# Performance work log

Hardware: AMD Instinct MI355X
Metric: run time of the kernel (lower is better)

## Reference

```python
"""Hybrid chunk-causal streaming-encoder layer (post-norm DeepNorm, parallel gated branches).

Inputs:  x (BATCH, SEQ, D_MODEL) float32, mem (BATCH, N_MEM, D_MODEL) float32, plus
         per-layer parameters (leading DEPTH axis) and one shared relative-bias table.
Output:  (BATCH, SEQ, D_MODEL).

Per layer, one combined input projection of the layer input feeds three parallel branches:
  A) S5 diagonal complex state-space layer (groups of 16 channels share one 64-dim state),
     associative scan over positions, Re(C.state) + D*u, GELU + GLU, times SiLU gate.
  B) differential attention (4 heads, two softmax maps, learned lambda, per-head RMSNorm),
     block-causal chunk mask, shared T5 relative-position bias, times SiLU gate.
  C) cross-attention (4 heads) into 256 memory tokens, times SiLU gate.
Each branch is projected to D_MODEL, branches are merged by per-channel sigmoid gates of the
input, one output projection, then x <- LayerNorm(alpha * x + out).
"""
import math
import jax, jax.numpy as jnp
from jax import lax

D_MODEL = 1024
BATCH = 8
SEQ = 4096
DEPTH = 1

CHUNK = 64
N_MEM = 256
Q_BLOCK = 128
SSM_WIDTH = D_MODEL // 2
SSM_GROUP = 16
SSM_GROUPS = SSM_WIDTH // SSM_GROUP
SSM_STATE = 64
DT_MIN = 1e-3
DT_MAX = 1e-1
DIFF_HEADS = 4
DIFF_HEAD_DIM = D_MODEL // 16
DIFF_QK = 2 * DIFF_HEADS * DIFF_HEAD_DIM
DIFF_V = DIFF_HEADS * 2 * DIFF_HEAD_DIM
MEM_HEADS = 4
MEM_HEAD_DIM = D_MODEL // 8
MEM_WIDTH = MEM_HEADS * MEM_HEAD_DIM
N_BRANCH = 3
REL_BUCKETS = 32
REL_MAX_DIST = 128
LN_EPS = 1e-5
RMS_EPS = 1e-5
NEG_INF = -1e30
DEEPNORM_ALPHA = (2.0 * DEPTH) ** 0.25
DEEPNORM_BETA = (8.0 * DEPTH) ** -0.25
SPLITS = [SSM_WIDTH, SSM_WIDTH, DIFF_QK, DIFF_QK, DIFF_V, DIFF_V, MEM_WIDTH, MEM_WIDTH, N_BRANCH * D_MODEL]
D_IN = SSM_WIDTH * 2 + DIFF_QK * 2 + DIFF_V * 2 + MEM_WIDTH * 2 + N_BRANCH * D_MODEL


def _split_points():
    pts, acc = [], 0
    for s in SPLITS[:-1]:
        acc += s
        pts.append(acc)
    return pts


def _layer_norm(h, g, b):
    hf = h.astype(jnp.float32)
    mu = jnp.mean(hf, axis=-1, keepdims=True)
    var = jnp.mean(jnp.square(hf - mu), axis=-1, keepdims=True)
    return ((hf - mu) * lax.rsqrt(var + LN_EPS) * g + b).astype(h.dtype)


def _t5_bucket(rel):
    half = REL_BUCKETS // 2
    max_exact = half // 2
    ret = jnp.where(rel > 0, half, 0)
    n = jnp.abs(rel)
    large = max_exact + (jnp.log(jnp.maximum(n, 1).astype(jnp.float32) / max_exact)
                         / math.log(REL_MAX_DIST / max_exact) * (half - max_exact)).astype(jnp.int32)
    large = jnp.minimum(large, half - 1)
    return ret + jnp.where(n < max_exact, n, large)


def _scan_op(e1, e2):
    a1, b1 = e1
    a2, b2 = e2
    return a2 * a1, a2 * b1 + b2


def _s5_branch(u, lam_re, lam_im, log_dt, b_re, b_im, c_re, c_im, d_skip, w_glu):
    bsz, seq, _ = u.shape
    uf = u.astype(jnp.float32)
    lam = lax.complex(lam_re.astype(jnp.float32), lam_im.astype(jnp.float32))
    dt = jnp.exp(log_dt.astype(jnp.float32))[:, None]
    lam_bar = jnp.exp(lam * dt)
    b = lax.complex(b_re.astype(jnp.float32), b_im.astype(jnp.float32))
    b_bar = ((lam_bar - 1.0) / lam)[..., None] * b
    ug = uf.reshape(bsz, seq, SSM_GROUPS, SSM_GROUP).astype(jnp.complex64)
    bu = jnp.einsum('bsgh,gph->bsgp', ug, b_bar)
    a = jnp.broadcast_to(lam_bar, (1, seq) + lam_bar.shape)
    _, states = lax.associative_scan(_scan_op, (a, bu), axis=1)
    c = lax.complex(c_re.astype(jnp.float32), c_im.astype(jnp.float32))
    y = jnp.real(jnp.einsum('bsgp,ghp->bsgh', states, c)).reshape(bsz, seq, SSM_WIDTH)
    y = jax.nn.gelu(y + d_skip.astype(jnp.float32) * uf)
    val, gate = jnp.split(y @ w_glu.astype(jnp.float32), 2, axis=-1)
    return (val * jax.nn.sigmoid(gate)).astype(u.dtype)


def _diff_attention(q, k, v, lambda_q1, lambda_k1, lambda_q2, lambda_k2, subln_w, rel_bias, lambda_init):
    bsz, seq, _ = q.shape
    scale = DIFF_HEAD_DIM ** -0.5
    q = q.reshape(bsz, seq, DIFF_HEADS, 2, DIFF_HEAD_DIM) * scale
    k = k.reshape(bsz, seq, DIFF_HEADS, 2, DIFF_HEAD_DIM)
    v = v.reshape(bsz, seq, DIFF_HEADS, 2 * DIFF_HEAD_DIM)
    lam = (jnp.exp(jnp.sum(lambda_q1.astype(jnp.float32) * lambda_k1.astype(jnp.float32)))
           - jnp.exp(jnp.sum(lambda_q2.astype(jnp.float32) * lambda_k2.astype(jnp.float32)))
           + lambda_init)
    dist = jnp.arange(-(seq - 1), seq)
    bias_d = rel_bias[_t5_bucket(dist)].astype(jnp.float32)
    n_blk = seq // Q_BLOCK
    qb = q.reshape(bsz, n_blk, Q_BLOCK, DIFF_HEADS, 2, DIFF_HEAD_DIM).transpose(1, 0, 2, 3, 4, 5)
    kpos = jnp.arange(seq)

    def attend(args):
        q_blk, blk = args
        qpos = blk * Q_BLOCK + jnp.arange(Q_BLOCK)
        s = jnp.einsum('bqhcd,bkhcd->bhcqk', q_blk, k).astype(jnp.float32)
        bias = bias_d[kpos[None, :] - qpos[:, None] + seq - 1]
        s = s + bias.transpose(2, 0, 1)[None, :, None]
        allowed = (kpos[None, :] // CHUNK) <= (qpos[:, None] // CHUNK)
        p = jax.nn.softmax(jnp.where(allowed, s, NEG_INF), axis=-1)
        a = p[:, :, 0] - lam * p[:, :, 1]
        return jnp.einsum('bhqk,bkhe->bqhe', a.astype(v.dtype), v)

    o = lax.map(attend, (qb, jnp.arange(n_blk)))
    o = o.transpose(1, 0, 2, 3, 4).reshape(bsz, seq, DIFF_HEADS, 2 * DIFF_HEAD_DIM).astype(jnp.float32)
    o = o * lax.rsqrt(jnp.mean(jnp.square(o), axis=-1, keepdims=True) + RMS_EPS) * subln_w
    o = o * (1.0 - lambda_init)
    return o.reshape(bsz, seq, DIFF_V)


def _memory_attention(q, mk, mv):
    bsz, seq, _ = q.shape
    n_mem = mk.shape[1]
    q = q.reshape(bsz, seq, MEM_HEADS, MEM_HEAD_DIM) * (MEM_HEAD_DIM ** -0.5)
    mk = mk.reshape(bsz, n_mem, MEM_HEADS, MEM_HEAD_DIM)
    mv = mv.reshape(bsz, n_mem, MEM_HEADS, MEM_HEAD_DIM)
    s = jnp.einsum('bshd,bmhd->bhsm', q, mk).astype(jnp.float32)
    p = jax.nn.softmax(s, axis=-1)
    o = jnp.einsum('bhsm,bmhd->bshd', p.astype(mv.dtype), mv)
    return o.reshape(bsz, seq, MEM_WIDTH)


def setup_inputs(seed: int = 0) -> dict:
    key = jax.random.key(seed)
    ks = jax.random.split(key, 32)
    nrm = jax.random.normal
    f32 = jnp.float32
    pts = _split_points()
    x = nrm(ks[0], (BATCH, SEQ, D_MODEL), f32)
    mem = nrm(ks[1], (BATCH, N_MEM, D_MODEL), f32)
    w_in = nrm(ks[2], (DEPTH, D_MODEL, D_IN), f32) * D_MODEL ** -0.5
    w_in = w_in.at[:, :, pts[3]:pts[4]].multiply(DEEPNORM_BETA)
    lam_re = -0.5 + 0.01 * nrm(ks[3], (DEPTH, SSM_GROUPS, SSM_STATE), f32)
    lam_im = (jnp.pi * jnp.arange(SSM_STATE, dtype=f32))[None, None, :] + 0.01 * nrm(ks[4], (DEPTH, SSM_GROUPS, SSM_STATE), f32)
    log_dt = jax.random.uniform(ks[5], (DEPTH, SSM_GROUPS), f32, math.log(DT_MIN), math.log(DT_MAX))
    b_re = nrm(ks[6], (DEPTH, SSM_GROUPS, SSM_STATE, SSM_GROUP), f32) * (2.0 * SSM_GROUP) ** -0.5
    b_im = nrm(ks[7], (DEPTH, SSM_GROUPS, SSM_STATE, SSM_GROUP), f32) * (2.0 * SSM_GROUP) ** -0.5
    c_re = nrm(ks[8], (DEPTH, SSM_GROUPS, SSM_GROUP, SSM_STATE), f32) * SSM_STATE ** -0.5
    c_im = nrm(ks[9], (DEPTH, SSM_GROUPS, SSM_GROUP, SSM_STATE), f32) * SSM_STATE ** -0.5
    d_skip = nrm(ks[10], (DEPTH, SSM_WIDTH), f32)
    w_glu = nrm(ks[11], (DEPTH, SSM_WIDTH, 2 * SSM_WIDTH), f32) * SSM_WIDTH ** -0.5
    lambda_q1 = 0.1 * nrm(ks[12], (DEPTH, DIFF_HEAD_DIM), f32)
    lambda_k1 = 0.1 * nrm(ks[13], (DEPTH, DIFF_HEAD_DIM), f32)
    lambda_q2 = 0.1 * nrm(ks[14], (DEPTH, DIFF_HEAD_DIM), f32)
    lambda_k2 = 0.1 * nrm(ks[15], (DEPTH, DIFF_HEAD_DIM), f32)
    subln_w = 1.0 + 0.01 * nrm(ks[16], (DEPTH, 2 * DIFF_HEAD_DIM), f32)
    rel_bias = 0.5 * nrm(ks[17], (REL_BUCKETS, DIFF_HEADS), f32)
    w_mem_kv = nrm(ks[18], (DEPTH, D_MODEL, 2 * MEM_WIDTH), f32) * D_MODEL ** -0.5
    w_mem_kv = w_mem_kv.at[:, :, MEM_WIDTH:].multiply(DEEPNORM_BETA)
    w_br_ssm = nrm(ks[19], (DEPTH, SSM_WIDTH, D_MODEL), f32) * SSM_WIDTH ** -0.5 * DEEPNORM_BETA
    w_br_diff = nrm(ks[20], (DEPTH, DIFF_V, D_MODEL), f32) * DIFF_V ** -0.5 * DEEPNORM_BETA
    w_br_mem = nrm(ks[21], (DEPTH, MEM_WIDTH, D_MODEL), f32) * MEM_WIDTH ** -0.5 * DEEPNORM_BETA
    w_out = nrm(ks[22], (DEPTH, D_MODEL, D_MODEL), f32) * D_MODEL ** -0.5 * DEEPNORM_BETA
    ln_g = 1.0 + 0.01 * nrm(ks[23], (DEPTH, D_MODEL), f32)
    ln_b = 0.01 * nrm(ks[24], (DEPTH, D_MODEL), f32)
    return {"x": x, "mem": mem, "w_in": w_in, "lam_re": lam_re, "lam_im": lam_im, "log_dt": log_dt,
            "b_re": b_re, "b_im": b_im, "c_re": c_re, "c_im": c_im, "d_skip": d_skip, "w_glu": w_glu,
            "lambda_q1": lambda_q1, "lambda_k1": lambda_k1, "lambda_q2": lambda_q2, "lambda_k2": lambda_k2,
            "subln_w": subln_w, "rel_bias": rel_bias, "w_mem_kv": w_mem_kv, "w_br_ssm": w_br_ssm,
            "w_br_diff": w_br_diff, "w_br_mem": w_br_mem, "w_out": w_out, "ln_g": ln_g, "ln_b": ln_b}


def reference(x, mem, w_in, lam_re, lam_im, log_dt, b_re, b_im, c_re, c_im, d_skip, w_glu,
              lambda_q1, lambda_k1, lambda_q2, lambda_k2, subln_w, rel_bias, w_mem_kv,
              w_br_ssm, w_br_diff, w_br_mem, w_out, ln_g, ln_b):
    bsz, seq, _ = x.shape
    pts = _split_points()
    h = x
    for layer in range(DEPTH):
        lambda_init = 0.8 - 0.6 * math.exp(-0.3 * layer)
        proj = h @ w_in[layer]
        u, z_ssm, dq, dk, dv, z_diff, mq, z_mem, gates = jnp.split(proj, pts, axis=-1)
        y_ssm = _s5_branch(u, lam_re[layer], lam_im[layer], log_dt[layer], b_re[layer], b_im[layer],
                           c_re[layer], c_im[layer], d_skip[layer], w_glu[layer])
        y_ssm = (y_ssm * jax.nn.silu(z_ssm)).astype(h.dtype)
        y_diff = _diff_attention(dq, dk, dv, lambda_q1[layer], lambda_k1[layer], lambda_q2[layer],
                                 lambda_k2[layer], subln_w[layer], rel_bias, lambda_init)
        y_diff = (y_diff * jax.nn.silu(z_diff.astype(jnp.float32))).astype(h.dtype)
        mk, mv = jnp.split(mem @ w_mem_kv[layer], 2, axis=-1)
        y_mem = (_memory_attention(mq, mk, mv) * jax.nn.silu(z_mem)).astype(h.dtype)
        g = jax.nn.sigmoid(gates.astype(jnp.float32)).reshape(bsz, seq, N_BRANCH, D_MODEL)
        merged = (g[:, :, 0] * (y_ssm @ w_br_ssm[layer])
                  + g[:, :, 1] * (y_diff @ w_br_diff[layer])
                  + g[:, :, 2] * (y_mem @ w_br_mem[layer]))
        out = merged.astype(h.dtype) @ w_out[layer]
        h = _layer_norm(DEEPNORM_ALPHA * h + out, ln_g[layer], ln_b[layer])
    return h
```

## Files before the change

### kernel.hip

```cpp
#include <hip/hip_runtime.h>
#include <hip/hip_cooperative_groups.h>
#include <cstdio>
#include <cstdint>
#include <cmath>

#ifndef REP_MASK
#define REP_MASK 0
#endif
#ifndef ONE_LAUNCH
#define ONE_LAUNCH 1
#endif
#ifndef USE_NAIVE_ATTN
#define USE_NAIVE_ATTN 0
#endif
#ifndef USE_NAIVE_S5
#define USE_NAIVE_S5 0
#endif
typedef unsigned short bf16;
typedef unsigned v4u __attribute__((ext_vector_type(4)));
typedef float f32x4 __attribute__((ext_vector_type(4)));

constexpr int NB = 8, SEQ = 4096, DM = 1024, T = NB * SEQ, DIN = 7168, NMEM = 256;
constexpr int NG = 32, NP = 64, NH16 = 16, CL = 64, NCOL = T / CL;
constexpr float LN_EPS = 1e-5f, RMS_EPS = 1e-5f, LOG2E = 1.4426950408889634f;
constexpr float ALPHA = 1.189207115002721f;
constexpr float LAMBDA_INIT = 0.2f;
constexpr float QS_DIFF = 0.125f * LOG2E, QS_MEM = 0.08838834764831845f * LOG2E;

constexpr size_t MiB = 1u << 20;
constexpr size_t WS_CTL = 0;
constexpr size_t WS_SC = 64 * 1024;
constexpr size_t WS_LP = 128 * 1024;
constexpr size_t WS_WINT = 1 * MiB, WS_WGLUT = 15 * MiB, WS_WMKVT = 16 * MiB, WS_WBRT = 18 * MiB, WS_WOUTT = 21 * MiB;
constexpr size_t WS_PROJ = 64 * MiB, SEGB = 32 * MiB;
constexpr size_t WS_UG = WS_PROJ, WS_ZS = WS_PROJ + SEGB, WS_DQ = WS_PROJ + 2 * SEGB, WS_DK = WS_PROJ + 3 * SEGB, WS_DV = WS_PROJ + 4 * SEGB,
                 WS_ZD = WS_PROJ + 5 * SEGB, WS_MQ = WS_PROJ + 6 * SEGB, WS_ZM = WS_PROJ + 7 * SEGB, WS_GT = WS_PROJ + 8 * SEGB;
constexpr size_t WS_YD = 24 * MiB;
constexpr size_t WS_YS = WS_UG;
constexpr size_t WS_MG = WS_DK;
constexpr size_t WS_END = 512 * MiB;
constexpr size_t DO_XB = 0, DO_VB = 0  , DO_YM = 32 * MiB  , DO_MEMB = 64 * MiB, DO_TGC = 68 * MiB, DO_WG = 70 * MiB, DO_GG = 78 * MiB,
                 DO_F = 87 * MiB, DO_HH = 95 * MiB, DO_MK = 103 * MiB, DO_MV = 105 * MiB;

struct Ctx {
    const float *x, *mem, *w_in, *lam_re, *lam_im, *log_dt, *b_re, *b_im, *c_re, *c_im, *d_skip, *w_glu, *lq1, *lk1, *lq2, *lk2, *subln, *rel_bias, *w_mem_kv,
        *w_br_ssm, *w_br_diff, *w_br_mem, *w_out, *ln_g, *ln_b;
    float* out; unsigned char* ws;
    int ph_lo, ph_hi, coop, pad;
};
#define WSP(T_, off) ((T_*)(c.ws + (off)))
#define DOP(T_, off) ((T_*)((unsigned char*)c.out + (off)))

__device__ __forceinline__ unsigned f2bf(float f) { unsigned u = __builtin_bit_cast(unsigned, f); return (u + 0x7fffu + ((u >> 16) & 1u)) >> 16; }
__device__ __forceinline__ float bf2f(bf16 h) { return __builtin_bit_cast(float, (unsigned)h << 16); }
__device__ __forceinline__ unsigned pk2(float lo, float hi) { return f2bf(lo) | (f2bf(hi) << 16); }
__device__ __forceinline__ float sigmoidf_(float v) { return 1.0f / (1.0f + __expf(-v)); }
__device__ __forceinline__ float siluf_(float v) { return v * sigmoidf_(v); }
__device__ __forceinline__ float gelu_tanh(float v) { const float u = 0.7978845608028654f * (v + 0.044715f * v * v * v); const float e = __expf(2.0f * u); const float th = 1.0f - 2.0f / (e + 1.0f); return 0.5f * v * (1.0f + th); }
// ... 213 lines not shown
    for (int i = tid; i < 64 * 128; i += 256) Qs[(i >> 7) * 129 + (i & 127)] = bf2f(Qg[(tok0 + (i >> 7)) * 512 + h * 128 + (i & 127)]);
    constexpr int NMAP = DIFF ? 2 : 1, DQK = DIFF ? 64 : 128;
    float m[NMAP], l[NMAP], o[NMAP][32];
#pragma unroll
    for (int mp = 0; mp < NMAP; ++mp) { m[mp] = -1e30f; l[mp] = 0.f;
#pragma unroll
        for (int i = 0; i < 32; ++i) o[mp][i] = 0.f; }
    const int ntile = DIFF ? 2 * (qc + 1) : NMEM / 32;
    for (int kt = 0; kt < ntile; ++kt) {
        __syncthreads();
        for (int i = tid; i < 32 * 128; i += 256) { const size_t r = kbase + kt * 32 + (i >> 7); Ks[(i >> 7) * 129 + (i & 127)] = bf2f(Kg[r * 512 + h * 128 + (i & 127)]); Vs[(i >> 7) * 132 + ((i & 127) >> 5) * 33 + (i & 31)] = bf2f(Vg[r * 512 + h * 128 + (i & 127)]); }
        __syncthreads();
#pragma unroll
        for (int mp = 0; mp < NMAP; ++mp) {
            float s[8]; float mx = -1e30f;
#pragma unroll
            for (int j = 0; j < 8; ++j) { const int kk = kq * 8 + j; float a = 0.f;
                for (int d = 0; d < DQK; ++d) a += Qs[row * 129 + mp * DQK + d] * Ks[kk * 129 + mp * DQK + d];
                if (DIFF) { const int rel = (kt * 32 + kk) - (q0 + row); a += rel >= -191 ? BT[rel + 191] : BT[0]; }
                s[j] = a; mx = fmaxf(mx, a); }
            mx = fmaxf(mx, __shfl_xor(mx, 1)); mx = fmaxf(mx, __shfl_xor(mx, 2));
            const float mn = fmaxf(m[mp], mx), al = exp2f(m[mp] - mn); m[mp] = mn; float ps = 0.f;
#pragma unroll
            for (int j = 0; j < 8; ++j) { const float pv = exp2f(s[j] - mn); ps += pv; Ps[(mp * 64 + row) * 33 + kq * 8 + j] = pv; }
            ps += __shfl_xor(ps, 1); ps += __shfl_xor(ps, 2);
            l[mp] = l[mp] * al + ps;
#pragma unroll
            for (int i = 0; i < 32; ++i) o[mp][i] *= al;
        }
        __syncthreads();
#pragma unroll
        for (int mp = 0; mp < NMAP; ++mp)
            for (int kk = 0; kk < 32; ++kk) { const float pv = Ps[(mp * 64 + row) * 33 + kk];
#pragma unroll
                for (int i = 0; i < 32; ++i) o[mp][i] += pv * Vs[kk * 132 + kq * 33 + i]; }
    }
    __syncthreads();
    if (DIFF) {
        const float lam = WSP(float, WS_SC)[0]; const float i0 = 1.0f / l[0], i1 = lam / l[NMAP - 1]; float ss = 0.f; float r[32];
#pragma unroll
        for (int i = 0; i < 32; ++i) { r[i] = o[0][i] * i0 - o[NMAP - 1][i] * i1; ss += r[i] * r[i]; }
        ss += __shfl_xor(ss, 1); ss += __shfl_xor(ss, 2);
        const float rs = rsqrtf(ss * (1.0f / 128.0f) + RMS_EPS) * (1.0f - LAMBDA_INIT);
#pragma unroll
        for (int i = 0; i < 32; ++i) { const int d = kq * 32 + i; const size_t idx = (tok0 + row) * 512 + h * 128 + d;
            WSP(bf16, WS_YD)[idx] = (bf16)f2bf(r[i] * rs * c.subln[d] * bf2f(WSP(bf16, WS_ZD)[idx])); }
    } else {
        const float i0 = 1.0f / l[0];
#pragma unroll
        for (int i = 0; i < 32; ++i) { const int d = kq * 32 + i; const size_t idx = (tok0 + row) * 512 + h * 128 + d;
            DOP(bf16, DO_YM)[idx] = (bf16)f2bf(o[0][i] * i0 * bf2f(WSP(bf16, WS_ZM)[idx])); }
    }
}
__device__ __forceinline__ void ln_rows(const Ctx& c, int gw, int NGW, int lane) {
    for (int r = gw; r < T; r += NGW) {
        f32x4* rp = (f32x4*)(c.out + (size_t)r * DM) + lane; f32x4 v[4]; float s = 0.f;
#pragma unroll
        for (int j = 0; j < 4; ++j) { v[j] = rp[64 * j]; s += (v[j].x + v[j].y) + (v[j].z + v[j].w); }
        for (int o = 1; o < 64; o <<= 1) s += __shfl_xor(s, o);
        const float mean = s * (1.0f / DM); float s2 = 0.f;
#pragma unroll
        for (int j = 0; j < 4; ++j) { v[j] = v[j] - mean; s2 += (v[j].x * v[j].x + v[j].y * v[j].y) + (v[j].z * v[j].z + v[j].w * v[j].w); }
        for (int o = 1; o < 64; o <<= 1) s2 += __shfl_xor(s2, o);
        const float rstd = rsqrtf(s2 * (1.0f / DM) + LN_EPS);
#pragma unroll
        for (int j = 0; j < 4; ++j) { const f32x4 g = ((const f32x4*)c.ln_g)[lane + 64 * j], bb = ((const f32x4*)c.ln_b)[lane + 64 * j]; rp[64 * j] = v[j] * rstd * g + bb; }
    }
}
__global__ void __launch_bounds__(256) k_ln(Ctx c) { ln_rows(c, blockIdx.x * 4 + (threadIdx.x >> 6), gridDim.x * 4, threadIdx.x & 63); }


namespace pg8 {
#define PG8_LAS __attribute__((address_space(3)))
typedef short bf16x8 __attribute__((ext_vector_type(8)));
typedef unsigned u32x4 __attribute__((ext_vector_type(4)));
constexpr int BM = 256, BK = 64, HALF = 128, HTB = HALF * BK * 2, STAGE_BYTES = 8 * HTB, NXCD = 8, WGM = 8;
__host__ __device__ __forceinline__ int lds_byte(int r, int c) { const int st = (r >> 4) * 2 + (c >> 5), rr = r & 15, cc = c & 31, ob = rr * 64 + cc * 2; return st * 1024 + (ob ^ (((ob >> 9) & 1) << 5)); }
__host__ __device__ __forceinline__ void stage_rc(int b, int& R, int& C) { const int st = b / 1024, sb = b % 1024, swz = sb ^ (((sb >> 9) & 1) << 5); R = (st >> 1) * 16 + swz / 64; C = (st & 1) * 32 + (swz % 64) / 2; }
__host__ __device__ __forceinline__ int perm32(int rho) { const int n = rho >> 4, i = rho & 15; return 8 * (i >> 2) + 4 * n + (i & 3); }
__device__ __forceinline__ unsigned cvt_pk_bf16(float lo, float hi) { unsigned r; asm volatile("v_cvt_pk_bf16_f32 %0, %1, %2" : "=v"(r) : "v"(lo), "v"(hi)); return r; }

struct GUnit { const char* A; const char* B; int nt, pm, pn, seg, last, cfg, aux; };
struct LoadCfg { unsigned voffA[2][2], voffB[2][2]; long hsA[2], hsB[2]; };
__device__ __forceinline__ void voff_plain(unsigned (&v)[2], int ld, bool perm) {
#pragma unroll
    for (int i = 0; i < 2; ++i) { int R, C; stage_rc(threadIdx.x * 16 + i * 8192, R, C); const int Rb = perm ? ((R & ~31) + perm32(R & 31)) : R; v[i] = (unsigned)(Rb * ld + C) * 2u; }
}
__device__ __forceinline__ bool tile_order(int nM, int nN, int G, int c, int i, int& pm, int& pn) {
    const int nwg = nM * nN; const long L = (long)i * G + c; if (L >= nwg) return false;
    int wgid = (int)L; { const int q = nwg / NXCD, r = nwg % NXCD, xcd = wgid % NXCD, off = wgid / NXCD; wgid = (xcd < r ? xcd * (q + 1) : r * (q + 1) + (xcd - r) * q) + off; }
    const int nig = WGM * nN, gid = wgid / nig, fm = gid * WGM, gsz = (nM - fm) < WGM ? (nM - fm) : WGM;
    pm = fm + ((wgid % nig) % gsz); pn = (wgid % nig) / gsz; return true;
}
template <class Epi, class Sched, bool ALIGN_EPI, bool SP2, int NCFG = 1>
__device__ __forceinline__ void gemm_phase(PG8_LAS unsigned char* lds, const LoadCfg& L, const Sched& S, const Epi& E) {
    const int tid = threadIdx.x, wid = __builtin_amdgcn_readfirstlane(tid >> 6), lane = tid & 63, wr = wid >> 2, wc = wid & 3, fr = lane & 15, fq = lane >> 4;
    const size_t kstep = (size_t)(BK * 2);
    const unsigned ldsw = (unsigned)wid * 1024u;
    const int aoff = lds_byte(wr * 64 + fr, fq * 8), boff = lds_byte(wc * 32 + fr, fq * 8);
#define PG8_SA(b, h) (((b) * 2 + (h)) * HTB)
#define PG8_SB(b, h) ((4 + (b) * 2 + (h)) * HTB)
#define PG8_STAGE(bufoff, gbase, voff) do { _Pragma("unroll") for (int _i = 0; _i < 2; ++_i) \
        __builtin_amdgcn_global_load_lds((const unsigned*)((const char*)(gbase) + (voff)[_i]), (PG8_LAS unsigned*)(lds + (bufoff) + ldsw + _i * 8192), 16, 0, 0); } while (0)
#define PG8_LDA(dst, b, h) do { _Pragma("unroll") for (int m = 0; m < 4; ++m) _Pragma("unroll") for (int k = 0; k < 2; ++k) dst[m][k] = *(const PG8_LAS bf16x8*)(lds + PG8_SA(b, h) + aoff + m * 2048 + k * 1024); } while (0)
#define PG8_LDB(dst, b, h) do { _Pragma("unroll") for (int n = 0; n < 2; ++n) _Pragma("unroll") for (int k = 0; k < 2; ++k) dst[n][k] = *(const PG8_LAS bf16x8*)(lds + PG8_SB(b, h) + boff + n * 2048 + k * 1024); } while (0)
#define PG8_MMA(ai, bj, At, Bt) do { __builtin_amdgcn_s_setprio(1); _Pragma("unroll") for (int m = 0; m < 4; ++m) _Pragma("unroll") for (int n = 0; n < 2; ++n) _Pragma("unroll") for (int k = 0; k < 2; ++k) \
        acc[ai][bj][m][n] = __builtin_amdgcn_mfma_f32_16x16x32_bf16(Bt[n][k], At[m][k], acc[ai][bj][m][n], 0, 0, 0); __builtin_amdgcn_s_setprio(0); } while (0)
#define PG8_WAIT_V(n) asm volatile("s_waitcnt vmcnt(" #n ")" ::: "memory")
#define PG8_WAIT_L(n) asm volatile("s_waitcnt lgkmcnt(" #n ")" ::: "memory")
#define PG8_BAR __builtin_amdgcn_s_barrier()
#define PG8_SCHED __builtin_amdgcn_sched_barrier(0)
    GUnit cur, nxt; int ui = 0;
    if (!S.next(0, cur)) return;
    f32x4 acc[2][2][4][2];
#pragma unroll
    for (int a = 0; a < 2; ++a)
#pragma unroll
        for (int b = 0; b < 2; ++b)
#pragma unroll
            for (int m = 0; m < 4; ++m)
#pragma unroll
                for (int n = 0; n < 2; ++n) acc[a][b][m][n] = (f32x4){0.f, 0.f, 0.f, 0.f};
// ... 285 lines not shown
                    else *(v4u*)(mg + (size_t)row * 1024 + col8) = pack8(acc[ai][bj][m][0] * a0, acc[ai][bj][m][1] * a1); } }
    }
};
struct EpiOut {
    const float* x; float* out;
    __device__ __forceinline__ void operator()(acc_t& acc, const pg8::GUnit& u, int wr, int wc, int fr, int fq) const {
        const int row0 = u.pm * 256 + wr * 64 + fr, col0 = u.pn * 256 + wc * 32 + 4 * fq;
#pragma unroll
        for (int ai = 0; ai < 2; ++ai)
#pragma unroll
            for (int m = 0; m < 4; ++m) { const size_t off = (size_t)(row0 + ai * 128 + m * 16) * 1024 + col0;
#pragma unroll
                for (int bj = 0; bj < 2; ++bj)
#pragma unroll
                    for (int n = 0; n < 2; ++n) { const f32x4 xv = *(const f32x4*)(x + off + bj * 128 + n * 16); *(f32x4*)(out + off + bj * 128 + n * 16) = xv * ALPHA + acc[ai][bj][m][n]; } }
    }
};

struct EpiF {
    float* F;
    __device__ __forceinline__ void operator()(acc_t& acc, const pg8::GUnit& u, int wr, int wc, int fr, int fq) const {
        const int row0 = u.pm * 256 + wr * 64 + fr, col0 = wc * 32 + 4 * fq; float* base = F + (size_t)u.aux * NCOL * 128;
#pragma unroll
        for (int ai = 0; ai < 2; ++ai)
#pragma unroll
            for (int m = 0; m < 4; ++m)
#pragma unroll
                for (int n = 0; n < 2; ++n) *(f32x4*)(base + (size_t)(row0 + ai * 128 + m * 16) * 128 + col0 + n * 16) = acc[ai][0][m][n];
    }
};
struct SchedF {
    const char* UG; const char* WG; int G, c;
    __device__ __forceinline__ bool next(int i, pg8::GUnit& u) const { const int idx = i * G + c; if (idx >= 64) return false; const int g = idx >> 1, pm = idx & 1;
        u.A = UG + ((size_t)g * NCOL + pm * 256) * 1024 * 2; u.B = WG + (size_t)g * 128 * 1024 * 2; u.nt = 16; u.pm = pm; u.pn = 0; u.seg = 0; u.last = 1; u.cfg = 0; u.aux = g; return true; }
};
struct EpiS5Y {
    const bf16* UG; const float* dskip; bf16* VB;
    __device__ __forceinline__ void operator()(acc_t& acc, const pg8::GUnit& u, int wr, int wc, int fr, int fq) const {
        if (!u.last) return;
        const int g = u.aux, row0 = u.pm * 256 + wr * 64 + fr;
#pragma unroll
        for (int bj = 0; bj < 2; ++bj) { const int n8 = u.pn * 256 + bj * 128 + wc * 32 + 8 * fq, i = n8 >> 4, h0 = n8 & 15;
            const f32x4 d0 = *(const f32x4*)(dskip + g * 16 + h0), d1 = *(const f32x4*)(dskip + g * 16 + h0 + 4);
#pragma unroll
            for (int ai = 0; ai < 2; ++ai)
#pragma unroll
                for (int m = 0; m < 4; ++m) { const int r = row0 + ai * 128 + m * 16; f32x4 u0, u1; unpack8(*(const v4u*)(UG + ((size_t)g * NCOL + r) * 1024 + n8), u0, u1);
                    auto ge = [](float v) { const float t = 0.7978845608028654f * (v + 0.044715f * v * v * v); return v * __builtin_amdgcn_rcpf(1.0f + __builtin_amdgcn_exp2f(-2.0f * LOG2E * t)); };
                    const f32x4 y0 = map4(acc[ai][bj][m][0] + d0 * u0, ge), y1 = map4(acc[ai][bj][m][1] + d1 * u1, ge);
                    *(v4u*)(VB + ((size_t)r * 64 + i) * 512 + g * 16 + h0) = pack8(y0, y1); } }
    }
};
struct SchedS5Y {
    const char* UG; const char* TGC; const char* HH; const char* GG; int G, c;
    __device__ __forceinline__ bool next(int i, pg8::GUnit& u) const { const int idx = (i >> 1) * G + c, s = i & 1; if (idx >= 256) return false; const int g = idx >> 3, pm = (idx >> 2) & 1, pn = 3 - (idx & 3);
        u.pm = pm; u.pn = pn; u.seg = s; u.last = s; u.cfg = s; u.aux = g;
        if (s == 0) { u.A = UG + ((size_t)g * NCOL + pm * 256) * 1024 * 2; u.B = TGC + (size_t)g * 16 * 127 * 16 * 2 - 512 * pn; u.nt = 4 * (pn + 1); }
        else { u.A = HH + ((size_t)g * NCOL + pm * 256) * 256 * 2; u.B = GG + ((size_t)g * 1024 + pn * 256) * 128 * 2; u.nt = 4; }
        return true; }
};
__device__ __forceinline__ void s5_scan(const Ctx& c, int gt, int ngt) {
    const float* F = DOP(float, DO_F); bf16* HH = DOP(bf16, DO_HH); const float* LP = WSP(float, WS_LP);
    for (int idx = gt; idx < NG * NB * NP; idx += ngt) {
        const int p = idx & 63, b = (idx >> 6) & 7, g = idx >> 9; const float ar = LP[(g * NP + p) * 2], ai = LP[(g * NP + p) * 2 + 1];
        float hr = 0.f, hi = 0.f; const float* f = F + ((size_t)g * NCOL + b * 64) * 128 + p; bf16* hh = HH + ((size_t)g * NCOL + b * 64) * 256 + p;
#pragma unroll 16
        for (int n = 0; n < 64; ++n) { hh[n * 256] = (bf16)f2bf(hr); hh[n * 256 + 64] = (bf16)f2bf(hi); hh[n * 256 + 128] = 0; hh[n * 256 + 192] = 0;
            const float fr = f[n * 128], fi = f[n * 128 + 64]; const float nr = ar * hr - ai * hi + fr, ni = ar * hi + ai * hr + fi; hr = nr; hi = ni; }
    }
}
struct SchedPlain {
    const char* A; const char* B; int nM, nN, G, c, nt; size_t tA, tB;
    __device__ __forceinline__ bool next(int i, pg8::GUnit& u) const { int pm, pn; if (!pg8::tile_order(nM, nN, G, c, i, pm, pn)) return false;
        u.A = A + (size_t)pm * tA; u.B = B + (size_t)pn * tB; u.nt = nt; u.pm = pm; u.pn = pn; u.seg = 0; u.last = 1; u.cfg = 0; u.aux = 0; return true; }
};
struct SchedMerge {
    const char* A0; const char* A1; const char* A2; const char* B; int G, c;
    __device__ __forceinline__ bool next(int i, pg8::GUnit& u) const { int pm, pn; const int s = i % 3; if (!pg8::tile_order(128, 4, G, c, i / 3, pm, pn)) return false;
        u.A = (s == 0 ? A0 : (s == 1 ? A1 : A2)) + (size_t)pm * 256 * 512 * 2; u.B = B + ((size_t)pn * 256 * 1536 + 512 * s) * 2; u.nt = 8; u.pm = pm; u.pn = pn; u.seg = s; u.last = (s == 2); u.cfg = 0; u.aux = 0; return true; }
};

constexpr int MK_LDS = 147456;
enum { PH_P0 = 0, PH_PROJ = 1, PH_MIX = 2, PH_SCAN = 3, PH_S5Y = 4, PH_GLU = 5, PH_MERGE = 6, PH_OUT = 7, PH_LN = 8, PH_N = 9 };
__global__ void __launch_bounds__(512, 2) mk_fwd(Ctx c) {
    extern __shared__ __attribute__((aligned(16))) unsigned char lds[];
    PG8_LAS unsigned char* L3 = (PG8_LAS unsigned char*)lds;
    const int G = gridDim.x, cu = blockIdx.x;
    const int lane = threadIdx.x & 63, wave = __builtin_amdgcn_readfirstlane(threadIdx.x >> 6);
#define IN(k) (c.ph_lo <= (k) && (k) < c.ph_hi)
#define REPEAT(k) for (int rep_ = 0; rep_ <= ((REP_MASK >> (k)) & 1); ++rep_) if (rep_ == 0 || (cooperative_groups::this_grid().sync(), true))
#define SEAM(k) do { if (c.coop && IN(k) && IN((k) + 1)) cooperative_groups::this_grid().sync(); } while (0)
    if (IN(PH_P0)) REPEAT(PH_P0) p0_prologue(c, cu * 8 + wave, G * 8, lane, (float*)(lds + wave * 16384));
    SEAM(PH_P0);
    if (IN(PH_PROJ)) REPEAT(PH_PROJ) {
        { pg8::LoadCfg L; pg8::voff_plain(L.voffA[0], 1024, false); pg8::voff_plain(L.voffB[0], 1024, true); L.hsA[0] = 128 * 1024 * 2; L.hsB[0] = 128 * 1024 * 2;
          SchedPlain S{(const char*)DOP(bf16, DO_XB), (const char*)WSP(bf16, WS_WINT), 128, 28, G, cu, 16, (size_t)256 * 1024 * 2, (size_t)256 * 1024 * 2};
          EpiP1 E{c.ws}; pg8::gemm_phase<EpiP1, SchedPlain, true, true>(L3, L, S, E); }
        { pg8::LoadCfg L; pg8::voff_plain(L.voffA[0], 1024, false); pg8::voff_plain(L.voffB[0], 1024, true); L.hsA[0] = 128 * 1024 * 2; L.hsB[0] = 128 * 1024 * 2;
          SchedPlain S{(const char*)DOP(bf16, DO_MEMB), (const char*)WSP(bf16, WS_WMKVT), 8, 4, G, cu, 16, (size_t)256 * 1024 * 2, (size_t)256 * 1024 * 2};
          EpiMKV E{DOP(bf16, DO_MK), DOP(bf16, DO_MV)}; pg8::gemm_phase<EpiMKV, SchedPlain, true, true>(L3, L, S, E); }
    }
    SEAM(PH_PROJ);
    if (IN(PH_MIX)) REPEAT(PH_MIX) {
#if !USE_NAIVE_ATTN
        att::attn_phase(c, L3, G, cu);
#endif
        pg8::LoadCfg L; pg8::voff_plain(L.voffA[0], 1024, false); pg8::voff_plain(L.voffB[0], 1024, false); L.hsA[0] = 128 * 1024 * 2; L.hsB[0] = 0;
        SchedF S{(const char*)WSP(bf16, WS_UG), (const char*)DOP(bf16, DO_WG), G, cu};
        EpiF E{DOP(float, DO_F)}; pg8::gemm_phase<EpiF, SchedF, true, true>(L3, L, S, E);
    }
    SEAM(PH_MIX);
    if (IN(PH_SCAN)) REPEAT(PH_SCAN) s5_scan(c, cu * 512 + threadIdx.x, G * 512);
    SEAM(PH_SCAN);
    if (IN(PH_S5Y)) REPEAT(PH_S5Y) {
        pg8::LoadCfg L; pg8::voff_plain(L.voffA[0], 1024, false); pg8::voff_plain(L.voffA[1], 256, false); pg8::voff_plain(L.voffB[1], 128, true);
        L.hsA[0] = 128 * 1024 * 2; L.hsA[1] = 128 * 256 * 2; L.hsB[0] = -256; L.hsB[1] = 128 * 128 * 2;
#pragma unroll
        for (int i = 0; i < 2; ++i) { int R, C; pg8::stage_rc(threadIdx.x * 16 + i * 8192, R, C); const int Rb = (R & ~31) + pg8::perm32(R & 31);
            L.voffB[0][i] = (unsigned)((Rb & 15) * 127 * 16 + (63 - (Rb >> 4)) * 16 + C) * 2u; }
        SchedS5Y S{(const char*)WSP(bf16, WS_UG), (const char*)DOP(bf16, DO_TGC), (const char*)DOP(bf16, DO_HH), (const char*)DOP(bf16, DO_GG), G, cu};
        EpiS5Y E{WSP(bf16, WS_UG), c.d_skip, DOP(bf16, DO_VB)}; pg8::gemm_phase<EpiS5Y, SchedS5Y, true, true, 2>(L3, L, S, E);
    }
    SEAM(PH_S5Y);
    if (IN(PH_GLU)) REPEAT(PH_GLU) {
        pg8::LoadCfg L; pg8::voff_plain(L.voffA[0], 512, false); pg8::voff_plain(L.voffB[0], 512, true); L.hsA[0] = 128 * 512 * 2; L.hsB[0] = 128 * 512 * 2;
        SchedPlain S{(const char*)DOP(bf16, DO_VB), (const char*)WSP(bf16, WS_WGLUT), 128, 4, G, cu, 8, (size_t)256 * 512 * 2, (size_t)256 * 512 * 2};
        EpiGLU E{WSP(bf16, WS_ZS), WSP(bf16, WS_YS)}; pg8::gemm_phase<EpiGLU, SchedPlain, true, true>(L3, L, S, E);
    }
    SEAM(PH_GLU);
    if (IN(PH_MERGE)) REPEAT(PH_MERGE) {
        pg8::LoadCfg L; pg8::voff_plain(L.voffA[0], 512, false); pg8::voff_plain(L.voffB[0], 1536, true); L.hsA[0] = 128 * 512 * 2; L.hsB[0] = 128 * 1536 * 2;
        SchedMerge S{(const char*)WSP(bf16, WS_YS), (const char*)WSP(bf16, WS_YD), (const char*)DOP(bf16, DO_YM), (const char*)WSP(bf16, WS_WBRT), G, cu};
        EpiMerge E{WSP(bf16, WS_GT), WSP(bf16, WS_MG)}; pg8::gemm_phase<EpiMerge, SchedMerge, true, true>(L3, L, S, E);
    }
    SEAM(PH_MERGE);
    if (IN(PH_OUT)) REPEAT(PH_OUT) {
        pg8::LoadCfg L; pg8::voff_plain(L.voffA[0], 1024, false); pg8::voff_plain(L.voffB[0], 1024, false); L.hsA[0] = 128 * 1024 * 2; L.hsB[0] = 128 * 1024 * 2;
        SchedPlain S{(const char*)WSP(bf16, WS_MG), (const char*)WSP(bf16, WS_WOUTT), 128, 4, G, cu, 16, (size_t)256 * 1024 * 2, (size_t)256 * 1024 * 2};
        EpiOut E{c.x, c.out}; pg8::gemm_phase<EpiOut, SchedPlain, true, true>(L3, L, S, E);
    }
    SEAM(PH_OUT);
    if (IN(PH_LN)) ln_rows(c, cu * 8 + wave, G * 8, lane);
#undef IN
#undef SEAM
#undef REPEAT
}

extern "C" void kernel_launch(void* const* d_in, const int* in_sizes, int n_in, void* d_out, int out_size, void* d_ws, size_t ws_size, hipStream_t stream) {
    static int ok = 0, grid = 0;
    if (ok == 0) {
        if (n_in != 25 || in_sizes[0] != T * DM || out_size != T * DM || ws_size < WS_END) { fprintf(stderr, "kernel_launch: unexpected shapes (n_in %d, in0 %d, out %d, ws %zu)\n", n_in, in_sizes[0], out_size, ws_size); ok = -1; return; }
        (void)hipFuncSetAttribute((const void*)mk_fwd, hipFuncAttributeMaxDynamicSharedMemorySize, MK_LDS);
        (void)hipFuncSetAttribute((const void*)nk_attn<true>, hipFuncAttributeMaxDynamicSharedMemorySize, 98304);
        (void)hipFuncSetAttribute((const void*)nk_attn<false>, hipFuncAttributeMaxDynamicSharedMemorySize, 98304);
        int dev = 0, cus = 0, per_cu = 0;
        (void)hipGetDevice(&dev); (void)hipDeviceGetAttribute(&cus, hipDeviceAttributeMultiprocessorCount, dev);
        (void)hipOccupancyMaxActiveBlocksPerMultiprocessor(&per_cu, (const void*)mk_fwd, 512, MK_LDS);
        grid = cus * (per_cu < 1 ? 1 : 1);
        if (per_cu < 1) fprintf(stderr, "kernel_launch: occupancy query reports %d blocks per CU\n", per_cu);
        ok = 1;
    }
    if (ok < 0) return;
    Ctx c{};
    const float** f = (const float**)&c.x;
    for (int i = 0; i < 25; ++i) f[i] = (const float*)d_in[i];
    c.out = (float*)d_out; c.ws = (unsigned char*)d_ws; c.ph_lo = 0; c.ph_hi = 0;
#if ONE_LAUNCH
    c.ph_lo = 0; c.ph_hi = PH_N; c.coop = 1;
    void* args[] = {&c};
    hipError_t e = hipLaunchCooperativeKernel((const void*)mk_fwd, dim3(grid), dim3(512), args, MK_LDS, stream);
    if (e != hipSuccess) fprintf(stderr, "cooperative launch failed: %s (grid %d)\n", hipGetErrorString(e), grid);
#else
    auto run = [&](int lo, int hi) { c.ph_lo = lo; c.ph_hi = hi; c.coop = 0; hipLaunchKernelGGL(mk_fwd, dim3(256), dim3(512), MK_LDS, stream, c); };
    run(PH_P0, PH_P0 + 1);
    run(PH_PROJ, PH_PROJ + 1);
#if USE_NAIVE_ATTN
    hipLaunchKernelGGL(nk_attn<true>, dim3(NB * 4 * 64), dim3(256), 83968, stream, c);
    hipLaunchKernelGGL(nk_attn<false>, dim3(NB * 4 * 64), dim3(256), 83968, stream, c);
#endif
#if USE_NAIVE_S5
    hipLaunchKernelGGL(nk_s5, dim3(NB * NG), dim3(64), 0, stream, c);
#else
    run(PH_MIX, PH_MIX + 1); run(PH_SCAN, PH_SCAN + 1); run(PH_S5Y, PH_S5Y + 1);
#endif
    run(PH_GLU, PH_GLU + 1);
    run(PH_MERGE, PH_MERGE + 1);
    run(PH_OUT, PH_OUT + 1);
    run(PH_LN, PH_LN + 1);
#endif
}
```

Measured before the change: 1.528 ms.

## Replace cooperative grid sync with hierarchical per-XCD atomic barrier

Swaps cooperative_groups grid syncs between phases for a custom two-level barrier. Blocks first count arrivals within their XCD, then one leader per XCD joins a top-level counter. The kernel now uses a normal launch, preceded by a memset that zeroes the control words, and assumes all blocks are co-resident with one per CU. Spin loops carry a timeout escape. Probe knobs (DUP_*, EXTRA_SYNCS, LN_DRY) are added with neutral defaults, and the LN routine gains a destination pointer. The gain hoped for is cheaper phase seams; the costs are an extra memset launch and a residency assumption that cooperative launch no longer enforces.

New measurement: 1.343 ms. -12.1%, faster.

```diff
diff --git a/kernel.hip b/kernel.hip
--- a/kernel.hip
+++ b/kernel.hip
@@ -4,6 +4,19 @@
 #include <cstdint>
 #include <cmath>
 
+#ifndef DUP_PROJ
+#define DUP_PROJ 1
+#define DUP_S5Y 1
+#define DUP_GLU 1
+#define DUP_MERGE 1
+#define DUP_OUT 1
+#endif
+#ifndef EXTRA_SYNCS
+#define EXTRA_SYNCS 0
+#endif
+#ifndef LN_DRY
+#define LN_DRY 0
+#endif
 #ifndef REP_MASK
 #define REP_MASK 0
 #endif
@@ -323,9 +336,9 @@
             DOP(bf16, DO_YM)[idx] = (bf16)f2bf(o[0][i] * i0 * bf2f(WSP(bf16, WS_ZM)[idx])); }
     }
 }
-__device__ __forceinline__ void ln_rows(const Ctx& c, int gw, int NGW, int lane) {
+__device__ __forceinline__ void ln_rows(const Ctx& c, int gw, int NGW, int lane, float* dst) {
     for (int r = gw; r < T; r += NGW) {
-        f32x4* rp = (f32x4*)(c.out + (size_t)r * DM) + lane; f32x4 v[4]; float s = 0.f;
+        f32x4* rp = (f32x4*)(c.out + (size_t)r * DM) + lane; f32x4* wp = (f32x4*)(dst + (size_t)r * DM) + lane; f32x4 v[4]; float s = 0.f;
 #pragma unroll
         for (int j = 0; j < 4; ++j) { v[j] = rp[64 * j]; s += (v[j].x + v[j].y) + (v[j].z + v[j].w); }
         for (int o = 1; o < 64; o <<= 1) s += __shfl_xor(s, o);
@@ -335,10 +348,10 @@
         for (int o = 1; o < 64; o <<= 1) s2 += __shfl_xor(s2, o);
         const float rstd = rsqrtf(s2 * (1.0f / DM) + LN_EPS);
 #pragma unroll
-        for (int j = 0; j < 4; ++j) { const f32x4 g = ((const f32x4*)c.ln_g)[lane + 64 * j], bb = ((const f32x4*)c.ln_b)[lane + 64 * j]; rp[64 * j] = v[j] * rstd * g + bb; }
-    }
-}
-__global__ void __launch_bounds__(256) k_ln(Ctx c) { ln_rows(c, blockIdx.x * 4 + (threadIdx.x >> 6), gridDim.x * 4, threadIdx.x & 63); }
+        for (int j = 0; j < 4; ++j) { const f32x4 g = ((const f32x4*)c.ln_g)[lane + 64 * j], bb = ((const f32x4*)c.ln_b)[lane + 64 * j]; wp[64 * j] = v[j] * rstd * g + bb; }
+    }
+}
+__global__ void __launch_bounds__(256) k_ln(Ctx c) { ln_rows(c, blockIdx.x * 4 + (threadIdx.x >> 6), gridDim.x * 4, threadIdx.x & 63, c.out); }
 
 
 namespace pg8 {
@@ -730,8 +743,8 @@
     }
 };
 struct SchedS5Y {
-    const char* UG; const char* TGC; const char* HH; const char* GG; int G, c;
-    __device__ __forceinline__ bool next(int i, pg8::GUnit& u) const { const int idx = (i >> 1) * G + c, s = i & 1; if (idx >= 256) return false; const int g = idx >> 3, pm = (idx >> 2) & 1, pn = 3 - (idx & 3);
+    const char* UG; const char* TGC; const char* HH; const char* GG; int G, c, dup;
+    __device__ __forceinline__ bool next(int i, pg8::GUnit& u) const { const int idx = ((i >> 1) / dup) * G + c, s = i & 1; if (idx >= 256) return false; const int g = idx >> 3, pm = (idx >> 2) & 1, pn = 3 - (idx & 3);
         u.pm = pm; u.pn = pn; u.seg = s; u.last = s; u.cfg = s; u.aux = g;
         if (s == 0) { u.A = UG + ((size_t)g * NCOL + pm * 256) * 1024 * 2; u.B = TGC + (size_t)g * 16 * 127 * 16 * 2 - 512 * pn; u.nt = 4 * (pn + 1); }
         else { u.A = HH + ((size_t)g * NCOL + pm * 256) * 256 * 2; u.B = GG + ((size_t)g * 1024 + pn * 256) * 128 * 2; u.nt = 4; }
@@ -748,15 +761,78 @@
     }
 }
 struct SchedPlain {
-    const char* A; const char* B; int nM, nN, G, c, nt; size_t tA, tB;
-    __device__ __forceinline__ bool next(int i, pg8::GUnit& u) const { int pm, pn; if (!pg8::tile_order(nM, nN, G, c, i, pm, pn)) return false;
+    const char* A; const char* B; int nM, nN, G, c, nt; size_t tA, tB; int dup;
+    __device__ __forceinline__ bool next(int i, pg8::GUnit& u) const { int pm, pn; if (!pg8::tile_order(nM, nN, G, c, i / dup, pm, pn)) return false;
         u.A = A + (size_t)pm * tA; u.B = B + (size_t)pn * tB; u.nt = nt; u.pm = pm; u.pn = pn; u.seg = 0; u.last = 1; u.cfg = 0; u.aux = 0; return true; }
 };
 struct SchedMerge {
-    const char* A0; const char* A1; const char* A2; const char* B; int G, c;
-    __device__ __forceinline__ bool next(int i, pg8::GUnit& u) const { int pm, pn; const int s = i % 3; if (!pg8::tile_order(128, 4, G, c, i / 3, pm, pn)) return false;
+    const char* A0; const char* A1; const char* A2; const char* B; int G, c, dup;
+    __device__ __forceinline__ bool next(int i, pg8::GUnit& u) const { int pm, pn; const int s = i % 3; if (!pg8::tile_order(128, 4, G, c, (i / 3) / dup, pm, pn)) return false;
         u.A = (s == 0 ? A0 : (s == 1 ? A1 : A2)) + (size_t)pm * 256 * 512 * 2; u.B = B + ((size_t)pn * 256 * 1536 + 512 * s) * 2; u.nt = 8; u.pm = pm; u.pn = pn; u.seg = s; u.last = (s == 2); u.cfg = 0; u.aux = 0; return true; }
 };
+
+
+#define XB_TMO      128
+#define XB_XCNT(j)  (256  + 64 * (j))
+#define XB_XSUB(j)  (1280 + 64 * (j))
+#define XB_XGEN(j)  (2304 + 64 * (j))
+#define XB_TOP      3328
+#define XB_TOPGEN   3392
+#define XCD_BAR_WORDS 3456
+#define XB_SPIN_CAP (1u << 18)
+#define LAS3 __attribute__((address_space(3)))
+__device__ __forceinline__ unsigned xb_ld(unsigned* p)              { return __hip_atomic_load(p, __ATOMIC_RELAXED, __HIP_MEMORY_SCOPE_AGENT); }
+__device__ __forceinline__ unsigned xb_add(unsigned* p, unsigned v) { return __hip_atomic_fetch_add(p, v, __ATOMIC_RELAXED, __HIP_MEMORY_SCOPE_AGENT); }
+__device__ __forceinline__ unsigned xb_xcc_id() { return (unsigned)__builtin_amdgcn_s_getreg((3 << 11) | 20) & 0xFu; }
+#define XB_SPIN(cond, bar) do { unsigned _sp = 0; while (cond) { __builtin_amdgcn_s_sleep(1); \
+    if ((++_sp & 255u) == 0u) { if (xb_ld(&(bar)[XB_TMO])) break; if (_sp > XB_SPIN_CAP) { atomicAdd(&(bar)[XB_TMO], 1u); break; } } } } while (0)
+struct XcdBarrier { unsigned* bar; unsigned x; volatile LAS3 unsigned* st; };
+__device__ __forceinline__ XcdBarrier xcd_barrier_post(unsigned* bar, volatile LAS3 unsigned* st) {
+    XcdBarrier b; b.bar = bar; b.x = xb_xcc_id(); b.st = st;
+    if (threadIdx.x == 0) (void)xb_add(&bar[XB_XCNT(b.x)], 1u);
+    return b;
+}
+__device__ __forceinline__ void xcd_barrier_complete(unsigned* bar, unsigned x, unsigned& nloc, unsigned& nx) {
+    const unsigned G = gridDim.x * gridDim.y * gridDim.z;
+    unsigned sum, cnt, mine, sp = 0u;
+    for (;;) {
+        sum = 0u; cnt = 0u; mine = 0u;
+#pragma unroll
+        for (unsigned j = 0; j < 16; ++j) { const unsigned c = xb_ld(&bar[XB_XCNT(j)]); sum += c; cnt += (c > 0u) ? 1u : 0u; mine = (j == x) ? c : mine; }
+        if (sum == G) break;
+        __builtin_amdgcn_s_sleep(1);
+        if ((++sp & 255u) == 0u) { if (xb_ld(&bar[XB_TMO])) break; if (sp > XB_SPIN_CAP) { atomicAdd(&bar[XB_TMO], 1u); break; } }
+    }
+    nloc = mine > 0u ? mine : 1u; nx = cnt > 0u ? cnt : 1u;
+}
+__device__ __forceinline__ void xcd_barrier(const XcdBarrier& b) {
+    asm volatile("s_waitcnt vmcnt(0)" ::: "memory");
+    __syncthreads();
+    if (threadIdx.x == 0) {
+        unsigned* bar = b.bar;
+        __builtin_amdgcn_s_waitcnt(0);
+        unsigned nloc = b.st[0], nx = b.st[1];
+        if (nloc == 0u) { xcd_barrier_complete(bar, b.x, nloc, nx); b.st[0] = nloc; b.st[1] = nx; }
+        const unsigned old = xb_add(&bar[XB_XSUB(b.x)], 1u);
+        const unsigned gen = old / nloc;
+        if (old + 1u == (gen + 1u) * nloc) {
+            __builtin_amdgcn_fence(__ATOMIC_RELEASE, "agent");
+            asm volatile("s_waitcnt vmcnt(0)" ::: "memory");
+            const unsigned og = xb_add(&bar[XB_TOP], 1u);
+            const unsigned tg = og / nx;
+            if (og + 1u == (tg + 1u) * nx) xb_add(&bar[XB_TOPGEN], 1u);
+            else XB_SPIN(xb_ld(&bar[XB_TOPGEN]) == tg, bar);
+            __builtin_amdgcn_fence(__ATOMIC_ACQUIRE, "agent");
+            xb_add(&bar[XB_XGEN(b.x)], 1u);
+            asm volatile("s_waitcnt vmcnt(0)" ::: "memory");
+        } else {
+            XB_SPIN(xb_ld(&bar[XB_XGEN(b.x)]) == gen, bar);
+            __builtin_amdgcn_fence(__ATOMIC_ACQUIRE, "agent");
+            asm volatile("s_waitcnt vmcnt(0)" ::: "memory");
+        }
+    }
+    __syncthreads();
+}
 
 constexpr int MK_LDS = 147456;
 enum { PH_P0 = 0, PH_PROJ = 1, PH_MIX = 2, PH_SCAN = 3, PH_S5Y = 4, PH_GLU = 5, PH_MERGE = 6, PH_OUT = 7, PH_LN = 8, PH_N = 9 };
@@ -765,17 +841,20 @@
     PG8_LAS unsigned char* L3 = (PG8_LAS unsigned char*)lds;
     const int G = gridDim.x, cu = blockIdx.x;
     const int lane = threadIdx.x & 63, wave = __builtin_amdgcn_readfirstlane(threadIdx.x >> 6);
+    XcdBarrier gbar; gbar.bar = (unsigned*)(c.ws + WS_CTL + 4096); gbar.x = 0; gbar.st = (volatile LAS3 unsigned*)(L3 + 131072 + 320);
+    if (c.coop) { if (threadIdx.x < 64) ((LAS3 unsigned*)(L3 + 131072))[threadIdx.x + 64] = 0u; __syncthreads(); gbar = xcd_barrier_post(gbar.bar, gbar.st); }
 #define IN(k) (c.ph_lo <= (k) && (k) < c.ph_hi)
-#define REPEAT(k) for (int rep_ = 0; rep_ <= ((REP_MASK >> (k)) & 1); ++rep_) if (rep_ == 0 || (cooperative_groups::this_grid().sync(), true))
-#define SEAM(k) do { if (c.coop && IN(k) && IN((k) + 1)) cooperative_groups::this_grid().sync(); } while (0)
+#define REPEAT(k) for (int rep_ = 0; rep_ <= ((REP_MASK >> (k)) & 1); ++rep_) if (rep_ == 0 || (xcd_barrier(gbar), true))
+#define SEAM(k) do { if (c.coop && IN(k) && IN((k) + 1)) xcd_barrier(gbar); } while (0)
     if (IN(PH_P0)) REPEAT(PH_P0) p0_prologue(c, cu * 8 + wave, G * 8, lane, (float*)(lds + wave * 16384));
     SEAM(PH_P0);
+    for (int e_ = 0; e_ < EXTRA_SYNCS; ++e_) xcd_barrier(gbar);
     if (IN(PH_PROJ)) REPEAT(PH_PROJ) {
         { pg8::LoadCfg L; pg8::voff_plain(L.voffA[0], 1024, false); pg8::voff_plain(L.voffB[0], 1024, true); L.hsA[0] = 128 * 1024 * 2; L.hsB[0] = 128 * 1024 * 2;
-          SchedPlain S{(const char*)DOP(bf16, DO_XB), (const char*)WSP(bf16, WS_WINT), 128, 28, G, cu, 16, (size_t)256 * 1024 * 2, (size_t)256 * 1024 * 2};
+          SchedPlain S{(const char*)DOP(bf16, DO_XB), (const char*)WSP(bf16, WS_WINT), 128, 28, G, cu, 16, (size_t)256 * 1024 * 2, (size_t)256 * 1024 * 2, DUP_PROJ};
           EpiP1 E{c.ws}; pg8::gemm_phase<EpiP1, SchedPlain, true, true>(L3, L, S, E); }
         { pg8::LoadCfg L; pg8::voff_plain(L.voffA[0], 1024, false); pg8::voff_plain(L.voffB[0], 1024, true); L.hsA[0] = 128 * 1024 * 2; L.hsB[0] = 128 * 1024 * 2;
-          SchedPlain S{(const char*)DOP(bf16, DO_MEMB), (const char*)WSP(bf16, WS_WMKVT), 8, 4, G, cu, 16, (size_t)256 * 1024 * 2, (size_t)256 * 1024 * 2};
+          SchedPlain S{(const char*)DOP(bf16, DO_MEMB), (const char*)WSP(bf16, WS_WMKVT), 8, 4, G, cu, 16, (size_t)256 * 1024 * 2, (size_t)256 * 1024 * 2, 1};
           EpiMKV E{DOP(bf16, DO_MK), DOP(bf16, DO_MV)}; pg8::gemm_phase<EpiMKV, SchedPlain, true, true>(L3, L, S, E); }
     }
     SEAM(PH_PROJ);
@@ -796,29 +875,30 @@
 #pragma unroll
         for (int i = 0; i < 2; ++i) { int R, C; pg8::stage_rc(threadIdx.x * 16 + i * 8192, R, C); const int Rb = (R & ~31) + pg8::perm32(R & 31);
             L.voffB[0][i] = (unsigned)((Rb & 15) * 127 * 16 + (63 - (Rb >> 4)) * 16 + C) * 2u; }
-        SchedS5Y S{(const char*)WSP(bf16, WS_UG), (const char*)DOP(bf16, DO_TGC), (const char*)DOP(bf16, DO_HH), (const char*)DOP(bf16, DO_GG), G, cu};
+        SchedS5Y S{(const char*)WSP(bf16, WS_UG), (const char*)DOP(bf16, DO_TGC), (const char*)DOP(bf16, DO_HH), (const char*)DOP(bf16, DO_GG), G, cu, DUP_S5Y};
         EpiS5Y E{WSP(bf16, WS_UG), c.d_skip, DOP(bf16, DO_VB)}; pg8::gemm_phase<EpiS5Y, SchedS5Y, true, true, 2>(L3, L, S, E);
     }
     SEAM(PH_S5Y);
     if (IN(PH_GLU)) REPEAT(PH_GLU) {
         pg8::LoadCfg L; pg8::voff_plain(L.voffA[0], 512, false); pg8::voff_plain(L.voffB[0], 512, true); L.hsA[0] = 128 * 512 * 2; L.hsB[0] = 128 * 512 * 2;
-        SchedPlain S{(const char*)DOP(bf16, DO_VB), (const char*)WSP(bf16, WS_WGLUT), 128, 4, G, cu, 8, (size_t)256 * 512 * 2, (size_t)256 * 512 * 2};
+        SchedPlain S{(const char*)DOP(bf16, DO_VB), (const char*)WSP(bf16, WS_WGLUT), 128, 4, G, cu, 8, (size_t)256 * 512 * 2, (size_t)256 * 512 * 2, DUP_GLU};
         EpiGLU E{WSP(bf16, WS_ZS), WSP(bf16, WS_YS)}; pg8::gemm_phase<EpiGLU, SchedPlain, true, true>(L3, L, S, E);
     }
     SEAM(PH_GLU);
     if (IN(PH_MERGE)) REPEAT(PH_MERGE) {
         pg8::LoadCfg L; pg8::voff_plain(L.voffA[0], 512, false); pg8::voff_plain(L.voffB[0], 1536, true); L.hsA[0] = 128 * 512 * 2; L.hsB[0] = 128 * 1536 * 2;
-        SchedMerge S{(const char*)WSP(bf16, WS_YS), (const char*)WSP(bf16, WS_YD), (const char*)DOP(bf16, DO_YM), (const char*)WSP(bf16, WS_WBRT), G, cu};
+        SchedMerge S{(const char*)WSP(bf16, WS_YS), (const char*)WSP(bf16, WS_YD), (const char*)DOP(bf16, DO_YM), (const char*)WSP(bf16, WS_WBRT), G, cu, DUP_MERGE};
         EpiMerge E{WSP(bf16, WS_GT), WSP(bf16, WS_MG)}; pg8::gemm_phase<EpiMerge, SchedMerge, true, true>(L3, L, S, E);
     }
     SEAM(PH_MERGE);
     if (IN(PH_OUT)) REPEAT(PH_OUT) {
         pg8::LoadCfg L; pg8::voff_plain(L.voffA[0], 1024, false); pg8::voff_plain(L.voffB[0], 1024, false); L.hsA[0] = 128 * 1024 * 2; L.hsB[0] = 128 * 1024 * 2;
-        SchedPlain S{(const char*)WSP(bf16, WS_MG), (const char*)WSP(bf16, WS_WOUTT), 128, 4, G, cu, 16, (size_t)256 * 1024 * 2, (size_t)256 * 1024 * 2};
+        SchedPlain S{(const char*)WSP(bf16, WS_MG), (const char*)WSP(bf16, WS_WOUTT), 128, 4, G, cu, 16, (size_t)256 * 1024 * 2, (size_t)256 * 1024 * 2, DUP_OUT};
         EpiOut E{c.x, c.out}; pg8::gemm_phase<EpiOut, SchedPlain, true, true>(L3, L, S, E);
     }
     SEAM(PH_OUT);
-    if (IN(PH_LN)) ln_rows(c, cu * 8 + wave, G * 8, lane);
+    if (IN(PH_LN)) { if (LN_DRY) { ln_rows(c, cu * 8 + wave, G * 8, lane, WSP(float, WS_PROJ + 8 * SEGB)); xcd_barrier(gbar); }
+        ln_rows(c, cu * 8 + wave, G * 8, lane, c.out); }
 #undef IN
 #undef SEAM
 #undef REPEAT
@@ -834,8 +914,8 @@
         int dev = 0, cus = 0, per_cu = 0;
         (void)hipGetDevice(&dev); (void)hipDeviceGetAttribute(&cus, hipDeviceAttributeMultiprocessorCount, dev);
         (void)hipOccupancyMaxActiveBlocksPerMultiprocessor(&per_cu, (const void*)mk_fwd, 512, MK_LDS);
-        grid = cus * (per_cu < 1 ? 1 : 1);
-        if (per_cu < 1) fprintf(stderr, "kernel_launch: occupancy query reports %d blocks per CU\n", per_cu);
+        if (per_cu < 1) { fprintf(stderr, "kernel_launch: occupancy query reports %d blocks per CU; nothing launched\n", per_cu); ok = -1; return; }
+        grid = cus;
         ok = 1;
     }
     if (ok < 0) return;
@@ -845,9 +925,8 @@
     c.out = (float*)d_out; c.ws = (unsigned char*)d_ws; c.ph_lo = 0; c.ph_hi = 0;
 #if ONE_LAUNCH
     c.ph_lo = 0; c.ph_hi = PH_N; c.coop = 1;
-    void* args[] = {&c};
-    hipError_t e = hipLaunchCooperativeKernel((const void*)mk_fwd, dim3(grid), dim3(512), args, MK_LDS, stream);
-    if (e != hipSuccess) fprintf(stderr, "cooperative launch failed: %s (grid %d)\n", hipGetErrorString(e), grid);
+    if (hipMemsetAsync((char*)d_ws + WS_CTL, 0, 65536, stream) != hipSuccess) { fprintf(stderr, "kernel_launch: memset of the control words failed\n"); return; }
+    hipLaunchKernelGGL(mk_fwd, dim3(grid), dim3(512), MK_LDS, stream, c);
 #else
     auto run = [&](int lo, int hi) { c.ph_lo = lo; c.ph_hi = hi; c.coop = 0; hipLaunchKernelGGL(mk_fwd, dim3(256), dim3(512), MK_LDS, stream, c); };
     run(PH_P0, PH_P0 + 1);
```
